# Kernel tuning notes

Hardware: AMD Instinct MI355X
Metric: run time of the kernel (lower is better)

The kernel has to match this reference:

```python
"""One inference step of a hybrid diffusion / flow-matching backbone: DEPTH interleaved layers.

Layer i uses token mixer (i mod 3): 0 = chunked gMLP spatial gating (chunks of 128 positions,
8 head groups), 1 = 2-D neighbourhood attention over the latent grid (min(8, ROWS) x 16 window,
learned 2-D relative position bias, QK-norm) with all context keys joined in one softmax,
2 = short gated convolution y = W_out(B * conv3(C * W_in x)). Every layer is followed by a
squared-ReLU MLP. Every sub-layer is pre-RMSNorm + adaLN (shift, scale, gate from SiLU(cond)
through a per-layer linear map); latent tokens use cond = c, context tokens use cond = c_ctx.
Context tokens read only context tokens; latent tokens read latents plus (in attention layers)
all context keys, taken from the cache in the denoising group.

Inputs:
  x_prompt (BATCH, SEQ, D_MODEL)               context tokens of new requests (group i)
  x_sample (DEC_BATCH, DEC_SEQ, D_MODEL)       noisy latent tokens (group ii), grid width GRID_W
  cache_k  (DEC_BATCH, N_B, PAST_LEN, N_HEADS, HEAD_DIM)  cached context keys (after QK-norm)
  cache_v  (DEC_BATCH, N_B, PAST_LEN, N_HEADS, HEAD_DIM)  cached context values
  c        (DEC_BATCH, D_MODEL)                conditioning of the denoising requests
  c_ctx    (D_MODEL,)                          learned context modulation vector
  followed by the weights.
Output tuple:
  y_prompt    (BATCH, SEQ, D_MODEL)
  y_sample    (DEC_BATCH, DEC_SEQ, D_MODEL)
  new_cache_k (BATCH, N_B, SEQ, N_HEADS, HEAD_DIM)
  new_cache_v (BATCH, N_B, SEQ, N_HEADS, HEAD_DIM)
"""
import jax
import jax.numpy as jnp
from jax import lax

D_MODEL = 1024
BATCH = 16
SEQ = 256
DEPTH = 4
DEC_BATCH = 8
DEC_SEQ = 1024
PAST_LEN = 512

GRID_W = 64
N_MIX = 3
N_A = (DEPTH + 2) // 3
N_B = (DEPTH + 1) // 3
N_C = DEPTH // 3
CHUNK = 128
A_HALF = 2 * D_MODEL
A_GROUPS = 8
N_HEADS = 16
HEAD_DIM = D_MODEL // N_HEADS
WIN_ROWS_MAX = 8
WIN_COLS = 16
CONV_W = 3
D_FF = 4 * D_MODEL
EPS = 1e-6


def rms_norm(x, g):
    xf = x.astype(jnp.float32)
    y = xf * lax.rsqrt(jnp.mean(xf * xf, axis=-1, keepdims=True) + EPS)
    return (y * g.astype(jnp.float32)).astype(x.dtype)


def modulation(cond, w, b):
    m = jax.nn.silu(cond) @ w + b
    return jnp.split(m[:, None, :], 6, axis=-1)


def modulate(h, shift, scale):
    return h * (1 + scale) + shift


def sq_relu_mlp(h, w1, w2):
    return jnp.square(jax.nn.relu(h @ w1)) @ w2


def chunk_gmlp(h, w_in, v_gain, ws, bs, w_out):
    b, l, _ = h.shape
    z = jax.nn.gelu(h @ w_in)
    u, v = jnp.split(z, 2, axis=-1)
    v = rms_norm(v, v_gain).reshape(b, l // CHUNK, CHUNK, A_GROUPS, A_HALF // A_GROUPS)
    s = jnp.einsum('gpq,bnqgc->bnpgc', ws, v) + bs.T[None, None, :, :, None]
    return (u * s.reshape(b, l, A_HALF)) @ w_out


def short_gated_conv(h, w_in, conv_w, conv_b, w_out):
    bg, cg, xt = jnp.split(h @ w_in, 3, axis=-1)
    z = cg * xt
    zc = lax.conv_general_dilated(z, conv_w[:, None, :], window_strides=(1,), padding=((1, 1),),
                                  dimension_numbers=('NWC', 'WIO', 'NWC'),
                                  feature_group_count=D_MODEL) + conv_b
    return (bg * zc) @ w_out


def qkv_heads(h, w_qkv, q_gain, k_gain):
    b, l, _ = h.shape
    qkv = (h @ w_qkv).reshape(b, l, 3, N_HEADS, HEAD_DIM)
    return rms_norm(qkv[:, :, 0], q_gain), rms_norm(qkv[:, :, 1], k_gain), qkv[:, :, 2]


def context_attention(q, k, v):
    b, l, _, _ = q.shape
    s = jnp.einsum('bqhd,bkhd->bhqk', q, k).astype(jnp.float32) * (HEAD_DIM ** -0.5)
    p = jax.nn.softmax(s, axis=-1).astype(v.dtype)
    return jnp.einsum('bhqk,bkhd->bqhd', p, v).reshape(b, l, D_MODEL)


def neighbourhood_attention(q, k, v, ck, cv, rpb):
    b, l, _, _ = q.shape
    rows = l // GRID_W
    wr = min(WIN_ROWS_MAX, rows)
    r = jnp.arange(rows)
    row_idx = jnp.clip(r - wr // 2, 0, rows - wr)[:, None] + jnp.arange(wr)[None, :]
    col = jnp.arange(GRID_W)
    col_start = jnp.clip(col - WIN_COLS // 2, 0, GRID_W - WIN_COLS)
    col_ok = (col[None, :] >= col_start[:, None]) & (col[None, :] < col_start[:, None] + WIN_COLS)
    rel_r = row_idx - r[:, None] + (WIN_ROWS_MAX - 1)
    rel_c = jnp.clip(col[None, :] - col[:, None] + (WIN_COLS - 1), 0, 2 * WIN_COLS - 2)
    bias = rpb[:, rel_r[:, None, :, None], rel_c[None, :, None, :]]
    bias = jnp.moveaxis(bias, 0, 1).astype(jnp.float32)
    qg = q.reshape(b, rows, GRID_W, N_HEADS, HEAD_DIM)
    k_band = k.reshape(b, rows, GRID_W, N_HEADS, HEAD_DIM)[:, row_idx]
    v_band = v.reshape(b, rows, GRID_W, N_HEADS, HEAD_DIM)[:, row_idx]
    scale = HEAD_DIM ** -0.5
    s_loc = jnp.einsum('brqhd,brikhd->brhqik', qg, k_band).astype(jnp.float32) * scale + bias
    s_loc = jnp.where(col_ok[:, None, :], s_loc, -jnp.inf)
    s_ctx = jnp.einsum('brqhd,bkhd->brhqk', qg, ck).astype(jnp.float32) * scale
    n_loc = wr * GRID_W
    s_all = jnp.concatenate([s_loc.reshape(b, rows, N_HEADS, GRID_W, n_loc), s_ctx], axis=-1)
    p = jax.nn.softmax(s_all, axis=-1).astype(v.dtype)
    p_loc = p[..., :n_loc].reshape(b, rows, N_HEADS, GRID_W, wr, GRID_W)
    o = (jnp.einsum('brhqik,brikhd->brqhd', p_loc, v_band)
         + jnp.einsum('brhqk,bkhd->brqhd', p[..., n_loc:], cv))
    return o.reshape(b, l, D_MODEL)


def setup_inputs(seed: int = 0) -> dict:
    key = jax.random.key(seed)
    ks = jax.random.split(key, 26)
    D = D_MODEL

    def nrm(k, shape, scale):
        return jax.random.normal(k, shape, jnp.float32) * scale

    return {
        'x_prompt': nrm(ks[0], (BATCH, SEQ, D), 1.0),
        'x_sample': nrm(ks[1], (DEC_BATCH, DEC_SEQ, D), 1.0),
        'cache_k': nrm(ks[2], (DEC_BATCH, N_B, PAST_LEN, N_HEADS, HEAD_DIM), 1.0),
        'cache_v': nrm(ks[3], (DEC_BATCH, N_B, PAST_LEN, N_HEADS, HEAD_DIM), 1.0),
        'c': nrm(ks[4], (DEC_BATCH, D), 1.0),
        'c_ctx': nrm(ks[5], (D,), 1.0),
        'norm_g': 1.0 + nrm(ks[6], (DEPTH, 2, D), 0.02),
        'ada_w': nrm(ks[7], (DEPTH, D, 6 * D), D ** -0.5),
        'ada_b': nrm(ks[8], (DEPTH, 6 * D), 0.02),
        'a_w_in': nrm(ks[9], (N_A, D, 2 * A_HALF), D ** -0.5),
        'a_v_gain': 1.0 + nrm(ks[10], (N_A, A_HALF), 0.02),
        'a_ws': nrm(ks[11], (N_A, A_GROUPS, CHUNK, CHUNK), CHUNK ** -0.5),
        'a_bs': 1.0 + nrm(ks[12], (N_A, A_GROUPS, CHUNK), 0.02),
        'a_w_out': nrm(ks[13], (N_A, A_HALF, D), A_HALF ** -0.5),
        'b_w_qkv': nrm(ks[14], (N_B, D, 3 * D), D ** -0.5),
        'b_q_gain': 1.0 + nrm(ks[15], (N_B, HEAD_DIM), 0.02),
        'b_k_gain': 1.0 + nrm(ks[16], (N_B, HEAD_DIM), 0.02),
        'b_rpb': nrm(ks[17], (N_B, N_HEADS, 2 * WIN_ROWS_MAX - 1, 2 * WIN_COLS - 1), 0.1),
        'b_w_o': nrm(ks[18], (N_B, D, D), D ** -0.5),
        'c_w_in': nrm(ks[19], (N_C, D, 3 * D), D ** -0.5),
        'c_conv_w': nrm(ks[20], (N_C, CONV_W, D), CONV_W ** -0.5),
        'c_conv_b': nrm(ks[21], (N_C, D), 0.02),
        'c_w_out': nrm(ks[22], (N_C, D, D), D ** -0.5),
        'ff_w1': nrm(ks[23], (DEPTH, D, D_FF), D ** -0.5),
        'ff_w2': nrm(ks[24], (DEPTH, D_FF, D), D_FF ** -0.5),
    }


def reference(x_prompt, x_sample, cache_k, cache_v, c, c_ctx, norm_g, ada_w, ada_b,
              a_w_in, a_v_gain, a_ws, a_bs, a_w_out,
              b_w_qkv, b_q_gain, b_k_gain, b_rpb, b_w_o,
              c_w_in, c_conv_w, c_conv_b, c_w_out, ff_w1, ff_w2):
    xp, xs = x_prompt, x_sample
    cp = jnp.broadcast_to(c_ctx, (xp.shape[0], c_ctx.shape[0]))
    new_k, new_v = [], []
    for i in range(DEPTH):
        kind, j = i % N_MIX, i // N_MIX
        mp = modulation(cp, ada_w[i], ada_b[i])
        ms = modulation(c, ada_w[i], ada_b[i])
        hp = modulate(rms_norm(xp, norm_g[i, 0]), mp[0], mp[1])
        hs = modulate(rms_norm(xs, norm_g[i, 0]), ms[0], ms[1])
        if kind == 0:
            op = chunk_gmlp(hp, a_w_in[j], a_v_gain[j], a_ws[j], a_bs[j], a_w_out[j])
            os_ = chunk_gmlp(hs, a_w_in[j], a_v_gain[j], a_ws[j], a_bs[j], a_w_out[j])
        elif kind == 1:
            qp, kp, vp = qkv_heads(hp, b_w_qkv[j], b_q_gain[j], b_k_gain[j])
            new_k.append(kp)
            new_v.append(vp)
            op = context_attention(qp, kp, vp) @ b_w_o[j]
            qs, ks_, vs = qkv_heads(hs, b_w_qkv[j], b_q_gain[j], b_k_gain[j])
            os_ = neighbourhood_attention(qs, ks_, vs, cache_k[:, j], cache_v[:, j], b_rpb[j]) @ b_w_o[j]
        else:
            op = short_gated_conv(hp, c_w_in[j], c_conv_w[j], c_conv_b[j], c_w_out[j])
            os_ = short_gated_conv(hs, c_w_in[j], c_conv_w[j], c_conv_b[j], c_w_out[j])
        xp = xp + mp[2] * op
        xs = xs + ms[2] * os_
        hp = modulate(rms_norm(xp, norm_g[i, 1]), mp[3], mp[4])
        hs = modulate(rms_norm(xs, norm_g[i, 1]), ms[3], ms[4])
        xp = xp + mp[5] * sq_relu_mlp(hp, ff_w1[i], ff_w2[i])
        xs = xs + ms[5] * sq_relu_mlp(hs, ff_w1[i], ff_w2[i])
    new_cache_k = jnp.stack(new_k, axis=1)
    new_cache_v = jnp.stack(new_v, axis=1)
    return (xp, xs, new_cache_k, new_cache_v)
```

## Files before the change

kernel.hip:

```cpp
#include <hip/hip_runtime.h>
#include <hip/hip_cooperative_groups.h>
#include <cstdio>
#include <cstdint>
namespace cg = cooperative_groups;

namespace pg8 {
#define PG8_LAS __attribute__((address_space(3)))
typedef unsigned short bf16_t;
typedef short bf16x8 __attribute__((ext_vector_type(8)));
typedef float f32x4 __attribute__((ext_vector_type(4)));
typedef unsigned u32x4 __attribute__((ext_vector_type(4)));
constexpr int BM = 256, BK = 64, HALF = 128, HTB = HALF * BK * 2  , STAGE_BYTES = 8 * HTB, NXCD = 8, WGM = 8;

__host__ __device__ __forceinline__ int lds_byte(int r, int c) { const int st = (r >> 4) * 2 + (c >> 5), rr = r & 15, cc = c & 31, ob = rr * 64 + cc * 2; return st * 1024 + (ob ^ (((ob >> 9) & 1) << 5)); }
__host__ __device__ __forceinline__ void stage_rc(int b, int& R, int& C) { const int st = b / 1024, sb = b % 1024, swz = sb ^ (((sb >> 9) & 1) << 5); R = (st >> 1) * 16 + swz / 64; C = (st & 1) * 32 + (swz % 64) / 2; }
__host__ __device__ __forceinline__ int perm32(int rho) { const int n = rho >> 4, i = rho & 15; return 8 * (i >> 2) + 4 * n + (i & 3); }

struct Unit { int pm, pn; };
struct Gemm { const bf16_t* A; const bf16_t* Bt; int M, N, K; };

struct StaticOrder {
    int nM, nN, nwg, G, c;
    __host__ __device__ void init(int M, int N, int G_, int c_) { nM = M / BM; nN = N / BM; nwg = nM * nN; G = G_; c = c_; }
    __host__ __device__ bool next(int i, Unit& u) const {
// ... 248 lines not shown
                float ss = 0.f;
#pragma unroll
                for (int bj = 0; bj < 2; ++bj)
#pragma unroll
                    for (int n = 0; n < 2; ++n) { const af4 v = acc[ai][bj][m][n]; ss += (v[0] * v[0] + v[1] * v[1]) + (v[2] * v[2] + v[3] * v[3]); }
                ss += __shfl_xor(ss, 16); ss += __shfl_xor(ss, 32);
                const float rstd = __builtin_amdgcn_rsqf(ss * (1.0f / 64.0f) + EPS);
#pragma unroll
                for (int bj = 0; bj < 2; ++bj) { f32x4 v0 = acc[ai][bj][m][0] * rstd * g[bj][0], v1 = acc[ai][bj][m][1] * rstd * g[bj][1];
                    v0 *= osc; v1 *= osc;
                    u32x4 w; w.x = cvt_pk_bf16(v0[0], v0[1]); w.y = cvt_pk_bf16(v0[2], v0[3]); w.z = cvt_pk_bf16(v1[0], v1[1]); w.w = cvt_pk_bf16(v1[2], v1[3]);
                    *(u32x4*)(dst + (size_t)row * D + col0 + 32 * bj) = w; } }
    }
};
struct EpiVTattn {
    static constexpr bool PERM = true, AFTER_DRAIN = false;
    bf16* O; float* ncv;
    __device__ __forceinline__ void operator()(ACC_T, const pg8::Unit& u, int wr, int wc, int fr, int fq) const {
        const int row0 = u.pm * 256 + wr * 64 + fr, col0 = u.pn * 256 + wc * 32 + 8 * fq;
#pragma unroll
        for (int ai = 0; ai < 2; ++ai)
#pragma unroll
            for (int m = 0; m < 4; ++m) { const int row = row0 + ai * 128 + m * 16; bf16* rowp = O + (size_t)row * T + col0;
#pragma unroll
                for (int bj = 0; bj < 2; ++bj) { const af4 v0 = acc[ai][bj][m][0], v1 = acc[ai][bj][m][1];
                    u32x4 w; w.x = cvt_pk_bf16(v0[0], v0[1]); w.y = cvt_pk_bf16(v0[2], v0[3]); w.z = cvt_pk_bf16(v1[0], v1[1]); w.w = cvt_pk_bf16(v1[2], v1[3]);
                    *(u32x4*)(rowp + bj * 128) = w; } }
    }
};
struct EpiConvIn {
    static constexpr bool PERM = true, AFTER_DRAIN = false;
    bf16* bg; bf16* z;
    __device__ __forceinline__ void operator()(ACC_T, const pg8::Unit& u, int wr, int wc, int fr, int fq) const {
        const int row0 = u.pm * 256 + wr * 64 + fr;
#pragma unroll
        for (int ai = 0; ai < 2; ++ai)
#pragma unroll
            for (int m = 0; m < 4; ++m) { const size_t row = (size_t)(row0 + ai * 128 + m * 16);
                if (u.pn < 4) {
#pragma unroll
                    for (int bj = 0; bj < 2; ++bj) { const af4 v0 = acc[ai][bj][m][0], v1 = acc[ai][bj][m][1];
                        u32x4 w; w.x = cvt_pk_bf16(v0[0], v0[1]); w.y = cvt_pk_bf16(v0[2], v0[3]); w.z = cvt_pk_bf16(v1[0], v1[1]); w.w = cvt_pk_bf16(v1[2], v1[3]);
                        *(u32x4*)(bg + row * D + u.pn * 256 + bj * 128 + wc * 32 + 8 * fq) = w; }
                } else {
                    const af4 v0 = acc[ai][0][m][0] * acc[ai][1][m][0], v1 = acc[ai][0][m][1] * acc[ai][1][m][1];
                    u32x4 w; w.x = cvt_pk_bf16(v0[0], v0[1]); w.y = cvt_pk_bf16(v0[2], v0[3]); w.z = cvt_pk_bf16(v1[0], v1[1]); w.w = cvt_pk_bf16(v1[2], v1[3]);
                    *(u32x4*)(z + row * D + (u.pn - 4) * 128 + wc * 32 + 8 * fq) = w; } }
    }
};
struct Args { const float* in[25]; float* out; unsigned char* ws; int ph_lo, ph_hi; };
enum { I_XP = 0, I_XS, I_CK, I_CV, I_C, I_CCTX, I_NORMG, I_ADAW, I_ADAB, I_AWIN, I_AVG, I_AWS, I_ABS, I_AWOUT, I_BWQKV, I_BQG, I_BKG, I_RPB, I_BWO, I_CWIN, I_CCW, I_CCB, I_CWOUT, I_FW1, I_FW2 };

#define LDS_WAIT() asm volatile("s_waitcnt lgkmcnt(0)" ::: "memory")
__device__ __forceinline__ float wave_sum(float v) {
#pragma unroll
    for (int o = 1; o < 64; o <<= 1) v += __shfl_xor(v, o);
    return v;
}
__device__ __forceinline__ int rowmap(int mode, int n) {
    if (mode == 1) { if (n >= 2048) return n; const int sect = n >> 10, hh = (n & 1023) >> 6, d = n & 63; return 256 * (sect * 4 + (hh >> 2)) + 128 * (d >> 5) + 32 * (hh & 3) + (d & 31); }
    if (mode == 2) { if (n < 1024) return n; const int s = (n >= 2048), ch = n - 1024 - 1024 * s; return 1024 + 256 * (ch >> 7) + 128 * s + (ch & 127); }
    return n;
}
__device__ __forceinline__ void transpose_item(const float* W, int K, int N, bf16* WT, int mode, LAS float* scr, int item, int lane) {
    const int nblk = N / 32, kb = item / nblk, nb = item % nblk, k0 = 64 * kb, n0 = 32 * nb;
#pragma unroll 8
    for (int i = 0; i < 32; ++i) { const int kk = 2 * i + (lane >> 5); scr[kk * 33 + (lane & 31)] = W[(size_t)(k0 + kk) * N + n0 + (lane & 31)]; }
    LDS_WAIT(); asm volatile("" ::: "memory");
    const int c = lane & 7; const int r0 = rowmap(mode, n0);
#pragma unroll
    for (int j = 0; j < 4; ++j) { const int n = (lane >> 3) + 8 * j; const LAS float* s = scr + (8 * c) * 33 + n;
        u32x4 o; o.x = cvt_pk_bf16(s[0 * 33], s[1 * 33]); o.y = cvt_pk_bf16(s[2 * 33], s[3 * 33]); o.z = cvt_pk_bf16(s[4 * 33], s[5 * 33]); o.w = cvt_pk_bf16(s[6 * 33], s[7 * 33]);
        *(u32x4*)(WT + (size_t)(r0 + n) * K + k0 + 8 * c) = o; }
    LDS_WAIT(); asm volatile("" ::: "memory");
}
__device__ __forceinline__ void p0_prologue(const Args& a, LAS unsigned char* lds, int tid, int lane, int wave, int G) {
    unsigned char* ws = a.ws;
    if ((int)blockIdx.x < 192) {
        LAS float* sc = (LAS float*)lds;
        LAS float* red = (LAS float*)(lds + 40960);
        for (int e = tid; e < NCOND * D; e += 512) { const int c = e >> 10, k = e & 1023; const float v = (c < 8) ? a.in[I_C][c * D + k] : a.in[I_CCTX][k]; sc[e] = v * __builtin_amdgcn_rcpf(1.0f + __builtin_amdgcn_exp2f(-LOG2E * v)); }
        __syncthreads();
        const int item = blockIdx.x, l = item / 48, n0 = (item % 48) * 128;
        const float* W = a.in[I_ADAW] + (size_t)l * D * MODW + n0 + 2 * lane;
        float acc0[NCOND], acc1[NCOND];
#pragma unroll
        for (int c = 0; c < NCOND; ++c) { acc0[c] = 0.f; acc1[c] = 0.f; }
        const int kbeg = wave * 128;
#pragma unroll 2
        for (int k = kbeg; k < kbeg + 128; k += 4) {
            const f32x2 w0 = *(const f32x2*)(W + (size_t)k * MODW), w1 = *(const f32x2*)(W + (size_t)(k + 1) * MODW), w2 = *(const f32x2*)(W + (size_t)(k + 2) * MODW), w3 = *(const f32x2*)(W + (size_t)(k + 3) * MODW);
#pragma unroll
            for (int c = 0; c < NCOND; ++c) { const f32x4 s = *(const LAS f32x4*)(sc + c * D + k);
                acc0[c] += s[0] * w0[0] + s[1] * w1[0] + s[2] * w2[0] + s[3] * w3[0]; acc1[c] += s[0] * w0[1] + s[1] * w1[1] + s[2] * w2[1] + s[3] * w3[1]; }
        }
#pragma unroll
        for (int c = 0; c < NCOND; ++c) { *(LAS f32x2*)(red + (wave * NCOND + c) * 128 + 2 * lane) = (f32x2){acc0[c], acc1[c]}; }
        __syncthreads();
        float* mod = (float*)(ws + WS_MOD);
        for (int e = tid; e < NCOND * 128; e += 512) { const int c = e >> 7, n = e & 127; float s = a.in[I_ADAB][l * MODW + n0 + n];
#pragma unroll
            for (int w = 0; w < 8; ++w) s += red[(w * NCOND + c) * 128 + n];
            mod[(size_t)(l * NCOND + c) * MODW + n0 + n] = s; }
        __syncthreads();
    }
    LAS float* scr = (LAS float*)(lds + wave * 16384);
    const int gw = blockIdx.x * 8 + wave, NGW = G * 8;
    constexpr int NIT = 28672;
    for (int it = gw; it < NIT; it += NGW) {
        int r = it;
#define TR(cnt, W, K, N, WT, mode) if (r < (cnt)) { transpose_item((W), (K), (N), (WT), (mode), scr, r, lane); continue; } r -= (cnt);
        TR(2048, a.in[I_AWIN], D, 4096, (bf16*)(ws + WS_WA_IN), 0)
        TR(2048, a.in[I_AWIN] + (size_t)D * 4096, D, 4096, (bf16*)(ws + WS_WA_IN + 8 * MiB), 0)
        TR(1024, a.in[I_AWOUT], AH, D, (bf16*)(ws + WS_WA_OUT), 0)
        TR(1024, a.in[I_AWOUT] + (size_t)AH * D, AH, D, (bf16*)(ws + WS_WA_OUT + 4 * MiB), 0)
        TR(1536, a.in[I_BWQKV], D, 3072, (bf16*)(ws + WS_WB_QKV), 1)
        TR(512, a.in[I_BWO], D, D, (bf16*)(ws + WS_WB_O), 0)
        TR(1536, a.in[I_CWIN], D, 3072, (bf16*)(ws + WS_WC_IN), 2)
        TR(512, a.in[I_CWOUT], D, D, (bf16*)(ws + WS_WC_OUT), 0)
        { const int l = r >> 11; if (l < 4) { transpose_item(a.in[I_FW1] + (size_t)l * D * FF, D, FF, (bf16*)(ws + WS_WF1 + (size_t)l * 8 * MiB), 0, scr, r & 2047, lane); continue; } r -= 8192; }
        { const int l = r >> 11; if (l < 4) { transpose_item(a.in[I_FW2] + (size_t)l * D * FF, FF, D, (bf16*)(ws + WS_WF2 + (size_t)l * 8 * MiB), 0, scr, r & 2047, lane); continue; } r -= 8192; }
        { const int b = r >> 8; transpose_item(a.in[I_CV] + (size_t)b * 512 * D, 512, D, (bf16*)(ws + WS_CVT) + (size_t)b * D * 512, 0, scr, r & 255, lane); }
#undef TR
    }
    { const f32x4* src = (const f32x4*)a.in[I_CK]; u32x4* dst = (u32x4*)(ws + WS_CKB);
      for (int e = blockIdx.x * 512 + tid; e < 8 * 512 * D / 8; e += G * 512) { const f32x4 v0 = src[2 * e], v1 = src[2 * e + 1];
          u32x4 w; w.x = cvt_pk_bf16(v0[0], v0[1]); w.y = cvt_pk_bf16(v0[2], v0[3]); w.z = cvt_pk_bf16(v1[0], v1[1]); w.w = cvt_pk_bf16(v1[2], v1[3]); dst[e] = w; } }
}
__device__ __forceinline__ void norm_phase(const Args& a, int l, int which, bool first, int lane, int wave, int G) {
    const float* g = a.in[I_NORMG] + (size_t)(l * 2 + which) * D;
    const float* mod = (const float*)(a.ws + WS_MOD) + (size_t)l * NCOND * MODW + which * 3 * D;
    bf16* H = (bf16*)(a.ws + WS_H);
    f32x4 gv[4];
#pragma unroll
    for (int j = 0; j < 4; ++j) gv[j] = *((const f32x4*)g + lane + 64 * j);
    for (int m = blockIdx.x * 8 + wave; m < T; m += G * 8) {
        const float* xr = first ? (m < TP ? a.in[I_XP] + (size_t)m * D : a.in[I_XS] + (size_t)(m - TP) * D) : a.out + (size_t)m * D;
        const float* mp = mod + (size_t)cond_of_row(m) * MODW;
        f32x4 v[4]; float s = 0.f;
#pragma unroll
        for (int j = 0; j < 4; ++j) { v[j] = *((const f32x4*)xr + lane + 64 * j); s += (v[j][0] * v[j][0] + v[j][1] * v[j][1]) + (v[j][2] * v[j][2] + v[j][3] * v[j][3]); }
        if (first) {
#pragma unroll
            for (int j = 0; j < 4; ++j) *((f32x4*)(a.out + (size_t)m * D) + lane + 64 * j) = v[j]; }
        const float rstd = __builtin_amdgcn_rsqf(wave_sum(s) * (1.0f / D) + EPS);
        u32x2* o8 = (u32x2*)(H + (size_t)m * D) + lane;
#pragma unroll
        for (int j = 0; j < 4; ++j) { const f32x4 sh = *((const f32x4*)mp + lane + 64 * j), scl = *((const f32x4*)(mp + D) + lane + 64 * j);
            const f32x4 y = (v[j] * rstd * gv[j]) * (scl + 1.0f) + sh;
            u32x2 w; w.x = cvt_pk_bf16(y[0], y[1]); w.y = cvt_pk_bf16(y[2], y[3]); o8[64 * j] = w; }
    }
}
#define MFMA32(a, b, c) __builtin_amdgcn_mfma_f32_32x32x16_bf16((a), (b), (c), 0, 0, 0)
__device__ __forceinline__ void gating_phase(const Args& a, int j, LAS unsigned char* lds, int tid, int lane, int wave, int G) {
    const bf16* U = (const bf16*)(a.ws + WS_BUF1); const bf16* VT = U + (size_t)T * AH; bf16* Aout = (bf16*)(a.ws + WS_BUF2);
    const float* part = (const float*)(a.ws + WS_PART);
    const float* wsm = a.in[I_AWS] + (size_t)j * 8 * 128 * 128; const float* bsm = a.in[I_ABS] + (size_t)j * 8 * 128; const float* gain = a.in[I_AVG] + (size_t)j * AH;
    LAS unsigned char* Al = lds;
    LAS float* rq = (LAS float*)(lds + 36864);
    LAS float* bsl = (LAS float*)(lds + 36864 + 512);
    const int l31 = lane & 31, hf = lane >> 5;
    for (int unit = blockIdx.x; unit < 768; unit += G) {
        const int chunk = unit >> 3, g = unit & 7, t0 = chunk * 128;
        if (tid < 128) { const f32x4* pp = (const f32x4*)(part + (size_t)(t0 + tid) * 16); const f32x4 p0 = pp[0], p1 = pp[1], p2 = pp[2], p3 = pp[3];
            const float s = ((p0[0] + p0[1]) + (p0[2] + p0[3])) + ((p1[0] + p1[1]) + (p1[2] + p1[3])) + ((p2[0] + p2[1]) + (p2[2] + p2[3])) + ((p3[0] + p3[1]) + (p3[2] + p3[3]));
            rq[tid] = __builtin_amdgcn_rsqf(s * (1.0f / AH) + EPS); bsl[tid] = bsm[g * 128 + tid]; }
        __syncthreads();
        { const int p = tid >> 2, q0 = (tid & 3) * 32; const float* src = wsm + ((size_t)g * 128 + p) * 128 + q0;
#pragma unroll
          for (int c = 0; c < 4; ++c) { const f32x4 w0 = *(const f32x4*)(src + 8 * c), w1 = *(const f32x4*)(src + 8 * c + 4); const f32x4 r0 = *(const LAS f32x4*)(rq + q0 + 8 * c), r1 = *(const LAS f32x4*)(rq + q0 + 8 * c + 4);
              u32x4 w; w.x = cvt_pk_bf16(w0[0] * r0[0], w0[1] * r0[1]); w.y = cvt_pk_bf16(w0[2] * r0[2], w0[3] * r0[3]); w.z = cvt_pk_bf16(w1[0] * r1[0], w1[1] * r1[1]); w.w = cvt_pk_bf16(w1[2] * r1[2], w1[3] * r1[3]);
              *(LAS u32x4*)(Al + p * 272 + (q0 + 8 * c) * 2) = w; } }
        __syncthreads();
        const int ch = g * 256 + wave * 32 + l31;
        const bf16* vp = VT + (size_t)ch * T + t0 + 8 * hf;
        bf16x8 bfr[8];
#pragma unroll
        for (int ks = 0; ks < 8; ++ks) bfr[ks] = *(const bf16x8*)(vp + 16 * ks);
        f32x16 acc[4];
#pragma unroll
        for (int mt = 0; mt < 4; ++mt) {
#pragma unroll
            for (int i = 0; i < 16; ++i) acc[mt][i] = 0.f;
#pragma unroll
            for (int ks = 0; ks < 8; ++ks) { const bf16x8 af = *(const LAS bf16x8*)(Al + (32 * mt + l31) * 272 + (16 * ks + 8 * hf) * 2); acc[mt] = MFMA32(af, bfr[ks], acc[mt]); }
        }
        const float gn = gain[ch];
#pragma unroll
        for (int mt = 0; mt < 4; ++mt)
#pragma unroll
            for (int i = 0; i < 16; ++i) { const int p = 32 * mt + 8 * (i >> 2) + 4 * hf + (i & 3); const size_t off = (size_t)(t0 + p) * AH + ch;
                const float s = acc[mt][i] * gn + bsl[p]; const float uu = bf2f(U[off]);
                Aout[off] = (bf16)(cvt_pk_bf16(uu * s, 0.f) & 0xffffu); }
        __syncthreads();
    }
}
__device__ __forceinline__ void conv_phase(const Args& a, int j, int lane, int wave, int G) {
    const bf16* BG = (const bf16*)(a.ws + WS_BUF1); const bf16* Z = BG + (size_t)T * D; bf16* A2 = (bf16*)(a.ws + WS_BUF2);
    const float* cw = a.in[I_CCW] + (size_t)j * 3 * D; const float* cb = a.in[I_CCB] + (size_t)j * D;
    for (int m = blockIdx.x * 8 + wave; m < T; m += G * 8) {
        const int tpos = m < TP ? (m & 255) : ((m - TP) & 1023), L = m < TP ? 256 : 1024;
        const bool hasp = tpos > 0, hasn = tpos < L - 1;
#pragma unroll
        for (int hh = 0; hh < 2; ++hh) { const int ch = 8 * lane + 512 * hh;
            const bf16x8 zc = *(const bf16x8*)(Z + (size_t)m * D + ch), bgv = *(const bf16x8*)(BG + (size_t)m * D + ch);
            bf16x8 zp = zc, zn = zc; if (hasp) zp = *(const bf16x8*)(Z + (size_t)(m - 1) * D + ch); if (hasn) zn = *(const bf16x8*)(Z + (size_t)(m + 1) * D + ch);
            float r[8];
#pragma unroll
            for (int e = 0; e < 8; ++e) { float v = cb[ch + e] + bf2f((unsigned short)zc[e]) * cw[D + ch + e];
                if (hasp) v += bf2f((unsigned short)zp[e]) * cw[ch + e]; if (hasn) v += bf2f((unsigned short)zn[e]) * cw[2 * D + ch + e];
                r[e] = v * bf2f((unsigned short)bgv[e]); }
            u32x4 w; w.x = cvt_pk_bf16(r[0], r[1]); w.y = cvt_pk_bf16(r[2], r[3]); w.z = cvt_pk_bf16(r[4], r[5]); w.w = cvt_pk_bf16(r[6], r[7]);
            *(u32x4*)(A2 + (size_t)m * D + ch) = w; }
    }
}
constexpr int AT_KP = 144, AT_VP = 136, AT_KB = 64 * AT_KP, AT_STAGE = 64 * AT_KP + 64 * AT_VP, AT_BUF0 = 2048;
template <bool LOCAL>
__device__ __forceinline__ void attn_stage(const bf16x8 (&qf)[4], const LAS unsigned char* kl, const LAS unsigned char* vl, f32x16& o0, f32x16& o1, float& mrun, float& lsum,
                                           const LAS float* rp, int cq, int cs, int l31, int hf) {
    f32x16 s0, s1;
#pragma unroll
    for (int i = 0; i < 16; ++i) { s0[i] = 0.f; s1[i] = 0.f; }
    const LAS unsigned char* kp = kl + l31 * AT_KP + hf * 16;
#pragma unroll
    for (int ks = 0; ks < 4; ++ks) { const bf16x8 ka = *(const LAS bf16x8*)(kp + ks * 32), kb = *(const LAS bf16x8*)(kp + 32 * AT_KP + ks * 32);
        s0 = MFMA32(ka, qf[ks], s0); s1 = MFMA32(kb, qf[ks], s1); }
    if (LOCAL) {
#pragma unroll
        for (int tl = 0; tl < 2; ++tl) {
            const int d0 = 32 * tl + 4 * hf - cq + 15, e0 = 32 * tl + 4 * hf - cs;
            float bias[16];
#pragma unroll
            for (int i = 0; i < 16; ++i) { int idx = d0 + 8 * (i >> 2) + (i & 3); idx = idx < 0 ? 0 : (idx > 30 ? 30 : idx); bias[i] = rp[idx]; }
            asm volatile("" : "+v"(bias[0]), "+v"(bias[1]), "+v"(bias[2]), "+v"(bias[3]), "+v"(bias[4]), "+v"(bias[5]), "+v"(bias[6]), "+v"(bias[7]),
                              "+v"(bias[8]), "+v"(bias[9]), "+v"(bias[10]), "+v"(bias[11]), "+v"(bias[12]), "+v"(bias[13]), "+v"(bias[14]), "+v"(bias[15]));
#pragma unroll
            for (int i = 0; i < 16; ++i) { const bool ok = (unsigned)(e0 + 8 * (i >> 2) + (i & 3)) < 16u;
                if (tl == 0) s0[i] = ok ? s0[i] + bias[i] : -INFINITY; else s1[i] = ok ? s1[i] + bias[i] : -INFINITY; }
        }
    }
    float mx = fmaxf(s0[0], s1[0]);
#pragma unroll
    for (int i = 1; i < 16; ++i) mx = fmaxf(mx, fmaxf(s0[i], s1[i]));
    mx = fmaxf(mx, __shfl_xor(mx, 32));
    const float mn = fmaxf(mrun, mx), sc = __builtin_amdgcn_exp2f(mrun - mn); mrun = mn;
    float ps = 0.f;
#pragma unroll
    for (int i = 0; i < 16; ++i) { s0[i] = __builtin_amdgcn_exp2f(s0[i] - mn); s1[i] = __builtin_amdgcn_exp2f(s1[i] - mn); ps += s0[i] + s1[i]; }
    lsum = lsum * sc + ps; o0 *= sc; o1 *= sc;
    bf16x8 pb[4];
    { u32x4 w; w.x = cvt_pk_bf16(s0[0], s0[1]); w.y = cvt_pk_bf16(s0[2], s0[3]); w.z = cvt_pk_bf16(s0[4], s0[5]); w.w = cvt_pk_bf16(s0[6], s0[7]); pb[0] = __builtin_bit_cast(bf16x8, w);
      w.x = cvt_pk_bf16(s0[8], s0[9]); w.y = cvt_pk_bf16(s0[10], s0[11]); w.z = cvt_pk_bf16(s0[12], s0[13]); w.w = cvt_pk_bf16(s0[14], s0[15]); pb[1] = __builtin_bit_cast(bf16x8, w);
      w.x = cvt_pk_bf16(s1[0], s1[1]); w.y = cvt_pk_bf16(s1[2], s1[3]); w.z = cvt_pk_bf16(s1[4], s1[5]); w.w = cvt_pk_bf16(s1[6], s1[7]); pb[2] = __builtin_bit_cast(bf16x8, w);
      w.x = cvt_pk_bf16(s1[8], s1[9]); w.y = cvt_pk_bf16(s1[10], s1[11]); w.z = cvt_pk_bf16(s1[12], s1[13]); w.w = cvt_pk_bf16(s1[14], s1[15]); pb[3] = __builtin_bit_cast(bf16x8, w); }
    const LAS unsigned char* vp = vl + l31 * AT_VP + hf * 8;
#pragma unroll
    for (int c = 0; c < 4; ++c) {
        const s16x4 a0 = *(const LAS s16x4*)(vp + c * 32), a1 = *(const LAS s16x4*)(vp + c * 32 + 16);
        const s16x4 b0 = *(const LAS s16x4*)(vp + 32 * AT_VP + c * 32), b1 = *(const LAS s16x4*)(vp + 32 * AT_VP + c * 32 + 16);
        o0 = MFMA32(__builtin_shufflevector(a0, a1, 0, 1, 2, 3, 4, 5, 6, 7), pb[c], o0);
        o1 = MFMA32(__builtin_shufflevector(b0, b1, 0, 1, 2, 3, 4, 5, 6, 7), pb[c], o1); }
}
__device__ __forceinline__ void attn_phase(const Args& a, LAS unsigned char* lds, int tid, int lane, int wave, int G) {
    const bf16* Q = (const bf16*)(a.ws + WS_BUF1); const bf16* Kb = Q + (size_t)T * D; const bf16* VT = Kb + (size_t)T * D;
    const bf16* CKB = (const bf16*)(a.ws + WS_CKB); const bf16* CVT = (const bf16*)(a.ws + WS_CVT);
    bf16* O = (bf16*)(a.ws + WS_BUF2);
    LAS float* rpl = (LAS float*)lds;
    const int l31 = lane & 31, hf = lane >> 5;
    { float* nck = a.out + (size_t)T * D; float* ncv = nck + (size_t)TP * D;
      for (int e = blockIdx.x * 512 + tid; e < TP * D / 8; e += G * 512) { const bf16x8 v = *((const bf16x8*)Kb + e); f32x4 lo, hi;
#pragma unroll
          for (int i = 0; i < 4; ++i) { lo[i] = bf2f((unsigned short)v[i]); hi[i] = bf2f((unsigned short)v[4 + i]); }
          *((f32x4*)nck + 2 * e) = lo; *((f32x4*)nck + 2 * e + 1) = hi; }
      LAS float* scr = (LAS float*)(lds + 2048 + wave * 8704);
      for (int item = blockIdx.x * 8 + wave; item < 2048; item += G * 8) { const int ch0 = (item >> 6) * 32, tok0 = (item & 63) * 64;
#pragma unroll 4
          for (int i = 0; i < 16; ++i) { const int cr = 2 * i + hf; const unsigned w = *(const unsigned*)(VT + (size_t)(ch0 + cr) * T + tok0 + 2 * l31);
              scr[(2 * l31) * 33 + cr] = __uint_as_float(w << 16); scr[(2 * l31 + 1) * 33 + cr] = __uint_as_float(w & 0xffff0000u); }
          LDS_WAIT(); asm volatile("" ::: "memory");
#pragma unroll 4
          for (int i = 0; i < 32; ++i) { const int tr = 2 * i + hf; ncv[(size_t)(tok0 + tr) * D + ch0 + l31] = scr[tr * 33 + l31]; }
          LDS_WAIT(); asm volatile("" ::: "memory"); } }
    const int srow = tid >> 3, schunk = tid & 7;
    for (int unit = blockIdx.x; unit < 768; unit += G) {
        int qrow, h, ns, b, r = 0, rlo = 0, tb = 0, cq = 0, cs = 0, start = 0;
        const bool nat = unit < 512;
        f32x16 o0, o1;
#pragma unroll
        for (int i = 0; i < 16; ++i) { o0[i] = 0.f; o1[i] = 0.f; }
        float mrun = -1e30f, lsum = 0.f;
        __syncthreads();
        if (nat) {
            b = unit >> 6; h = (unit >> 2) & 15; r = 4 * (unit & 3) + (wave >> 1); const int half = wave & 1;
            if (tid < 465) rpl[tid] = a.in[I_RPB][h * 465 + tid] * LOG2E;
            tb = TP + b * 1024; qrow = tb + r * 64 + 32 * half + l31;
            start = r - 4; start = start < 0 ? 0 : (start > 8 ? 8 : start);
            cq = 32 * half + l31; cs = cq - 8; cs = cs < 0 ? 0 : (cs > 48 ? 48 : cs);
            rlo = 4 * (unit & 3) - 4; rlo = rlo < 0 ? 0 : (rlo > 8 ? 8 : rlo); int rhi = 4 * (unit & 3) + 3 - 4; rhi = (rhi < 0 ? 0 : (rhi > 8 ? 8 : rhi)) + 7;
            ns = 8 + (rhi - rlo + 1);
        } else { b = (unit - 512) >> 4; h = (unit - 512) & 15; qrow = b * 256 + 32 * wave + l31; ns = 4; }
        bf16x8 qf[4];
        { const bf16* qp = Q + (size_t)qrow * D + h * 64 + 8 * hf;
#pragma unroll
          for (int ks = 0; ks < 4; ++ks) qf[ks] = *(const bf16x8*)(qp + 16 * ks); }
        u32x4 kr, vr;
#define AT_ISSUE(st) do { const bf16* ks_; const bf16* vs_; \
            if (!nat) { ks_ = Kb + (size_t)(b * 256 + 64 * (st) + srow) * D + h * 64 + 8 * schunk; vs_ = VT + (size_t)(h * 64 + srow) * T + b * 256 + 64 * (st) + 8 * schunk; } \
            else if ((st) < 8) { ks_ = CKB + (size_t)(b * 512 + 64 * (st) + srow) * D + h * 64 + 8 * schunk; vs_ = CVT + (size_t)(b * D + h * 64 + srow) * 512 + 64 * (st) + 8 * schunk; } \
            else { const int t0_ = tb + (rlo + (st) - 8) * 64; ks_ = Kb + (size_t)(t0_ + srow) * D + h * 64 + 8 * schunk; vs_ = VT + (size_t)(h * 64 + srow) * T + t0_ + 8 * schunk; } \
            kr = *(const u32x4*)ks_; vr = *(const u32x4*)vs_; } while (0)
        AT_ISSUE(0);
        for (int st = 0; st < ns; ++st) {
            LAS unsigned char* buf = lds + AT_BUF0 + (st & 1) * AT_STAGE;
            *(LAS u32x4*)(buf + srow * AT_KP + schunk * 16) = kr;
            *(LAS u32x2*)(buf + AT_KB + srow * AT_VP + schunk * 16) = (u32x2){vr.x, vr.y}; *(LAS u32x2*)(buf + AT_KB + srow * AT_VP + schunk * 16 + 8) = (u32x2){vr.z, vr.w};
            if (st + 1 < ns) AT_ISSUE(st + 1);
            __syncthreads();
            if (!nat || st < 8) attn_stage<false>(qf, buf, buf + AT_KB, o0, o1, mrun, lsum, rpl, 0, 0, l31, hf);
            else { const int rr = rlo + st - 8; if (rr >= start && rr < start + 8) attn_stage<true>(qf, buf, buf + AT_KB, o0, o1, mrun, lsum, rpl + (rr - r + 7) * 31, cq, cs, l31, hf); }
        }
#undef AT_ISSUE
        const float inv = 1.0f / (lsum + __shfl_xor(lsum, 32));
        bf16* op = O + (size_t)qrow * D + h * 64 + 4 * hf;
#pragma unroll
        for (int b4 = 0; b4 < 4; ++b4) {
            u32x2 w; w.x = cvt_pk_bf16(o0[4 * b4] * inv, o0[4 * b4 + 1] * inv); w.y = cvt_pk_bf16(o0[4 * b4 + 2] * inv, o0[4 * b4 + 3] * inv); *(u32x2*)(op + 8 * b4) = w;
            w.x = cvt_pk_bf16(o1[4 * b4] * inv, o1[4 * b4 + 1] * inv); w.y = cvt_pk_bf16(o1[4 * b4 + 2] * inv, o1[4 * b4 + 3] * inv); *(u32x2*)(op + 32 + 8 * b4) = w; }
    }
}
#define XB_TMO      128
#define XB_XCNT(j)  (256  + 64 * (j))
#define XB_XSUB(j)  (1280 + 64 * (j))
#define XB_XGEN(j)  (2304 + 64 * (j))
#define XB_TOP      3328
#define XB_TOPGEN   3392
#define XCD_BAR_WORDS 3456
#define XB_SPIN_CAP (1u << 18)

__device__ __forceinline__ unsigned xb_ld(unsigned* p)              { return __hip_atomic_load(p, __ATOMIC_RELAXED, __HIP_MEMORY_SCOPE_AGENT); }
__device__ __forceinline__ unsigned xb_add(unsigned* p, unsigned v) { return __hip_atomic_fetch_add(p, v, __ATOMIC_RELAXED, __HIP_MEMORY_SCOPE_AGENT); }
__device__ __forceinline__ unsigned xb_xcc_id() { return (unsigned)__builtin_amdgcn_s_getreg((3 << 11) | 20) & 0xFu; }
#define XB_SPIN(cond, bar) do { unsigned _sp = 0; while (cond) { __builtin_amdgcn_s_sleep(1); \
    if ((++_sp & 255u) == 0u) { if (xb_ld(&(bar)[XB_TMO])) break; if (_sp > XB_SPIN_CAP) { atomicAdd(&(bar)[XB_TMO], 1u); break; } } } } while (0)

struct XcdBarrier {
    unsigned* bar; unsigned x;
    volatile LAS unsigned* st;
};

__device__ __forceinline__ XcdBarrier xcd_barrier_post(unsigned* bar, volatile LAS unsigned* st) {
    XcdBarrier b; b.bar = bar; b.x = xb_xcc_id(); b.st = st;
    if (threadIdx.x == 0) (void)xb_add(&bar[XB_XCNT(b.x)], 1u);
    return b;
}
__device__ __forceinline__ void xcd_barrier_complete(unsigned* bar, unsigned x, unsigned& nloc, unsigned& nx) {
    const unsigned G = gridDim.x * gridDim.y * gridDim.z;
    unsigned sum, cnt, mine, sp = 0u;
    for (;;) {
        sum = 0u; cnt = 0u; mine = 0u;
#pragma unroll
        for (unsigned j = 0; j < 16; ++j) { const unsigned c = xb_ld(&bar[XB_XCNT(j)]); sum += c; cnt += (c > 0u) ? 1u : 0u; mine = (j == x) ? c : mine; }
        if (sum == G) break;
        __builtin_amdgcn_s_sleep(1);
        if ((++sp & 255u) == 0u) { if (xb_ld(&bar[XB_TMO])) break; if (sp > XB_SPIN_CAP) { atomicAdd(&bar[XB_TMO], 1u); break; } }
    }
    nloc = mine > 0u ? mine : 1u; nx = cnt > 0u ? cnt : 1u;
}

__device__ __forceinline__ void xcd_barrier(const XcdBarrier& b) {
    asm volatile("s_waitcnt vmcnt(0)" ::: "memory");
    __syncthreads();
    if (threadIdx.x == 0) {
        unsigned* bar = b.bar;
        __builtin_amdgcn_s_waitcnt(0);
        unsigned nloc = b.st[0], nx = b.st[1];
        if (nloc == 0u) { xcd_barrier_complete(bar, b.x, nloc, nx); b.st[0] = nloc; b.st[1] = nx; }
        const unsigned old = xb_add(&bar[XB_XSUB(b.x)], 1u);
        const unsigned gen = old / nloc;
        if (old + 1u == (gen + 1u) * nloc) {
            __builtin_amdgcn_fence(__ATOMIC_RELEASE, "agent");
            asm volatile("s_waitcnt vmcnt(0)" ::: "memory");
            const unsigned og = xb_add(&bar[XB_TOP], 1u);
            const unsigned tg = og / nx;
            if (og + 1u == (tg + 1u) * nx) xb_add(&bar[XB_TOPGEN], 1u);
            else XB_SPIN(xb_ld(&bar[XB_TOPGEN]) == tg, bar);
            __builtin_amdgcn_fence(__ATOMIC_ACQUIRE, "agent");
            xb_add(&bar[XB_XGEN(b.x)], 1u);
            asm volatile("s_waitcnt vmcnt(0)" ::: "memory");
        } else {
            XB_SPIN(xb_ld(&bar[XB_XGEN(b.x)]) == gen, bar);
            __builtin_amdgcn_fence(__ATOMIC_ACQUIRE, "agent");
            asm volatile("s_waitcnt vmcnt(0)" ::: "memory");
        }
    }
    __syncthreads();
}


struct EpiU {
    static constexpr bool PERM = true, AFTER_DRAIN = false;
    int type; int ldc; bf16* b0; bf16* b1; const float* f0; const float* f1; float* o0;
    __device__ __forceinline__ void operator()(ACC_T, const pg8::Unit& u, int wr_, int wc_, int fr_, int fq_) const {
        int wr = wr_, wc = wc_, fr = fr_, fq = fq_; asm volatile("" : "+s"(wr), "+s"(wc), "+v"(fr), "+v"(fq));
        switch (type) {
            case 0: { EpiAct<1> E{b0, ldc}; E(acc, u, wr, wc, fr, fq); } break;
            case 1: { EpiAct<2> E{b0, ldc}; E(acc, u, wr, wc, fr, fq); } break;
            case 2: { EpiVT E{b0, o0}; E(acc, u, wr, wc, fr, fq); } break;
            case 3: { EpiRes E{o0, f0}; E(acc, u, wr, wc, fr, fq); } break;
            case 4: { EpiQK E{b0, b1, f0, f1, o0}; E(acc, u, wr, wc, fr, fq); } break;
            case 5: { EpiVTattn E{b0, o0}; E(acc, u, wr, wc, fr, fq); } break;
            default: { EpiConvIn E{b0, b1}; E(acc, u, wr, wc, fr, fq); } break;
        }
    }
};
#ifndef DUP
#define DUP 0
#endif
#ifndef DUPK
#define DUPK 7
#endif
constexpr size_t WS_SCR = 296 * MiB;
#ifndef EN
#define EN 0xffff
#endif
__global__ void __launch_bounds__(512, 2) fwd_kernel(Args a) {
    extern __shared__ __attribute__((aligned(16))) unsigned char lds_raw[];
    LAS unsigned char* lds = (LAS unsigned char*)lds_raw;
    cg::grid_group grid = cg::this_grid();
    const int G = gridDim.x;
    unsigned char* ws = a.ws;
    if (threadIdx.x < 16) ((LAS unsigned*)(lds + 131072 + 64))[threadIdx.x] = 0u;
    if (blockIdx.x == 0) for (int i = threadIdx.x; i < XCD_BAR_WORDS; i += 512) ((unsigned*)(ws + WS_CTL))[i] = 0u;
    __syncthreads();
    XcdBarrier xb; xb.bar = (unsigned*)(ws + WS_CTL); xb.x = 0; xb.st = (volatile LAS unsigned*)(lds + 131072 + 64);
    for (int ph = a.ph_lo; ph < a.ph_hi; ++ph) {
        const int sdup = ph == 0 ? 0 : 1 + (ph - 1) % 7;
        int nrep = (((DUP >> sdup) & 1) && ((DUPK >> (ph == 0 ? 0 : ((ph - 1) / 7) % 3)) & 1)) ? 2 : 1; asm volatile("" : "+s"(nrep));
#pragma clang loop unroll(disable)
        for (int rep = 0; rep < nrep; ++rep) {
        int tid = threadIdx.x; asm volatile("" : "+v"(tid));
        const int lane = tid & 63, wave = __builtin_amdgcn_readfirstlane(tid >> 6);
        bf16* H = (bf16*)(ws + WS_H); bf16* B1 = (bf16*)(ws + WS_BUF1); bf16* B2 = (bf16*)(ws + WS_BUF2);
        if (ph == 0) { if (EN & 1) p0_prologue(a, lds, tid, lane, wave, G); }
        else {
            const int l = (ph - 1) / 7, s = (ph - 1) % 7, kind = l % 3, j = l / 3;
            const float* modl = (const float*)(ws + WS_MOD) + (size_t)l * NCOND * MODW;
            if (s == 0 || s == 4) { if (EN & 2) norm_phase(a, l, s == 4, ph == 1, lane, wave, G); }
            else if (s == 2) {
                if (kind == 0) { if (EN & 512) gating_phase(a, j, lds, tid, lane, wave, G); }
                else if (kind == 1) { if (EN & 1024) attn_phase(a, lds, tid, lane, wave, G); }
                else { if (EN & 2048) conv_phase(a, j, lane, wave, G); }
            } else if (EN & 4) {
                for (int gi = 0; gi < 2; ++gi) {
                    const bf16* A = H; const bf16* Bt; int M = T, N, K = D, shift = 0; EpiU E{};
                    if (s == 5) { if (gi) break; Bt = (const bf16*)(ws + WS_WF1 + (size_t)l * 8 * MiB); N = FF; E.type = 1; E.b0 = B1; E.ldc = FF; }
                    else if (s == 6) { if (gi) break; A = B1; Bt = (const bf16*)(ws + WS_WF2 + (size_t)l * 8 * MiB); N = D; K = FF; E.type = 3; E.o0 = (nrep == 2 && rep == 0) ? (float*)(ws + WS_SCR) : a.out; E.f0 = modl + 5 * D; }
                    else if (s == 3) { if (gi) break; A = B2; Bt = (const bf16*)(ws + (kind == 0 ? WS_WA_OUT + (size_t)j * 4 * MiB : (kind == 1 ? WS_WB_O : WS_WC_OUT))); N = D; K = kind == 0 ? AH : D; E.type = 3; E.o0 = (nrep == 2 && rep == 0) ? (float*)(ws + WS_SCR) : a.out; E.f0 = modl + 2 * D; }
                    else if (kind == 0) { const bf16* W = (const bf16*)(ws + WS_WA_IN + (size_t)j * 8 * MiB);
                        if (gi == 0) { Bt = W; N = AH; E.type = 0; E.b0 = B1; E.ldc = AH; }
                        else { A = W + (size_t)AH * D; Bt = H; M = AH; N = T; shift = 128; E.type = 2; E.b0 = B1 + (size_t)T * AH; E.o0 = (float*)(ws + WS_PART); } }
                    else if (kind == 1) { const bf16* W = (const bf16*)(ws + WS_WB_QKV);
                        if (gi == 0) { Bt = W; N = 2048; E.type = 4; E.b0 = B1; E.b1 = B1 + (size_t)T * D; E.f0 = a.in[I_BQG] + j * 64; E.f1 = a.in[I_BKG] + j * 64; E.o0 = a.out + (size_t)T * D; }
                        else { A = W + (size_t)2048 * D; Bt = H; M = D; N = T; shift = 128; E.type = 5; E.b0 = B1 + (size_t)2 * T * D; E.o0 = a.out + (size_t)T * D + (size_t)TP * D; } }
                    else { if (gi) break; Bt = (const bf16*)(ws + WS_WC_IN); N = 3072; E.type = 6; E.b0 = B1; E.b1 = B1 + (size_t)T * D; }
                    pg8::Gemm g{A, Bt, M, N, K}; pg8::StaticOrder S; S.init(M, N, G, (int)((blockIdx.x + shift) % G));
                    pg8::gemm_phase<EpiU, pg8::StaticOrder, true, true>(lds, g, S, E);
                }
            }
        }
        }
        if (ph + 1 < a.ph_hi) {
            if (ph == a.ph_lo) { grid.sync(); xb = xcd_barrier_post((unsigned*)(ws + WS_CTL), (volatile LAS unsigned*)(lds + 131072 + 64)); }
            else { xcd_barrier(xb); if (DUP & 256) xcd_barrier(xb); }
        }
    }
}

#ifndef N_LAUNCH_MODE
#define N_LAUNCH_MODE 1
#endif
extern "C" void kernel_launch(void* const* d_in, const int* in_sizes, int n_in, void* d_out, int out_size, void* d_ws, size_t ws_size, hipStream_t stream) {
    static int grid = 0;
    if (grid == 0) {
        if (n_in != 25 || ws_size < WS_END) { fprintf(stderr, "kernel_launch: unexpected n_in %d or ws_size %zu\n", n_in, ws_size); grid = -1; return; }
        int dev = 0, cus = 0, per_cu = 0;
        hipGetDevice(&dev); hipDeviceGetAttribute(&cus, hipDeviceAttributeMultiprocessorCount, dev);
        if (hipFuncSetAttribute((const void*)fwd_kernel, hipFuncAttributeMaxDynamicSharedMemorySize, LDS_BYTES) != hipSuccess) { fprintf(stderr, "kernel_launch: hipFuncSetAttribute failed\n"); grid = -1; return; }
        if (hipOccupancyMaxActiveBlocksPerMultiprocessor(&per_cu, (const void*)fwd_kernel, 512, LDS_BYTES) != hipSuccess || per_cu < 1) { fprintf(stderr, "kernel_launch: occupancy query says %d\n", per_cu); per_cu = 1; }
        (void)hipGetLastError();
        grid = cus * per_cu;
        fprintf(stderr, "kernel_launch: grid %d (cus %d x %d)\n", grid, cus, per_cu);
    }
    if (grid < 0) return;
    Args a{};
    for (int i = 0; i < 25; ++i) a.in[i] = (const float*)d_in[i];
    a.out = (float*)d_out; a.ws = (unsigned char*)d_ws;
#if N_LAUNCH_MODE == 1
    a.ph_lo = 0; a.ph_hi = NPHASE;
    void* args[] = {&a};
    hipError_t e = hipLaunchCooperativeKernel((const void*)fwd_kernel, dim3(grid), dim3(512), args, LDS_BYTES, stream);
    if (e != hipSuccess) fprintf(stderr, "cooperative launch failed: %s (grid %d)\n", hipGetErrorString(e), grid);
#else
    for (int ph = 0; ph < NPHASE; ++ph) { a.ph_lo = ph; a.ph_hi = ph + 1; hipLaunchKernelGGL(fwd_kernel, dim3(grid), dim3(512), LDS_BYTES, stream, a); }
#endif
}
```

Measured before the change: 2.065 ms.

## Rework gMLP gating with 16x16 MFMA, vectorized epilogue, and sliding-window conv

The gating phase now uses 16x16x32 MFMA tiles so each lane owns 8 contiguous output channels. That makes the U read and the Aout write 16-byte vector accesses instead of scalar bf16 stores. LDS is double-buffered by iteration parity, which removes the trailing barrier, and the V fragments are prefetched before the first barrier. The conv phase assigns each thread a 12-row strip of one 8-channel slice: conv weights are loaded once per strip and the Z neighbours are reused across rows as a sliding window. The risks are extra LDS use and a changed MFMA fragment mapping, which must exactly match the permuted channel layout.

```diff
diff --git a/kernel.hip b/kernel.hip
--- a/kernel.hip
+++ b/kernel.hip
@@ -424,19 +424,28 @@
     }
 }
 #define MFMA32(a, b, c) __builtin_amdgcn_mfma_f32_32x32x16_bf16((a), (b), (c), 0, 0, 0)
+#define MFMA16(a, b, c) __builtin_amdgcn_mfma_f32_16x16x32_bf16((a), (b), (c), 0, 0, 0)
 __device__ __forceinline__ void gating_phase(const Args& a, int j, LAS unsigned char* lds, int tid, int lane, int wave, int G) {
     const bf16* U = (const bf16*)(a.ws + WS_BUF1); const bf16* VT = U + (size_t)T * AH; bf16* Aout = (bf16*)(a.ws + WS_BUF2);
     const float* part = (const float*)(a.ws + WS_PART);
     const float* wsm = a.in[I_AWS] + (size_t)j * 8 * 128 * 128; const float* bsm = a.in[I_ABS] + (size_t)j * 8 * 128; const float* gain = a.in[I_AVG] + (size_t)j * AH;
-    LAS unsigned char* Al = lds;
-    LAS float* rq = (LAS float*)(lds + 36864);
-    LAS float* bsl = (LAS float*)(lds + 36864 + 512);
-    const int l31 = lane & 31, hf = lane >> 5;
-    for (int unit = blockIdx.x; unit < 768; unit += G) {
+    const int fr = lane & 15, fq = lane >> 4;
+    int it = 0;
+    for (int unit = blockIdx.x; unit < 768; unit += G, ++it) {
+        LAS unsigned char* Al = lds + (it & 1) * 36864;
+        LAS float* rq = (LAS float*)(lds + 73728 + (it & 1) * 1024);
+        LAS float* bsl = rq + 128;
         const int chunk = unit >> 3, g = unit & 7, t0 = chunk * 128;
         if (tid < 128) { const f32x4* pp = (const f32x4*)(part + (size_t)(t0 + tid) * 16); const f32x4 p0 = pp[0], p1 = pp[1], p2 = pp[2], p3 = pp[3];
             const float s = ((p0[0] + p0[1]) + (p0[2] + p0[3])) + ((p1[0] + p1[1]) + (p1[2] + p1[3])) + ((p2[0] + p2[1]) + (p2[2] + p2[3])) + ((p3[0] + p3[1]) + (p3[2] + p3[3]));
             rq[tid] = __builtin_amdgcn_rsqf(s * (1.0f / AH) + EPS); bsl[tid] = bsm[g * 128 + tid]; }
+        const int cb = g * 256 + wave * 32;
+        bf16x8 afr[2][4];
+#pragma unroll
+        for (int n = 0; n < 2; ++n) { const bf16* vp = VT + (size_t)(cb + 8 * (fr >> 2) + 4 * n + (fr & 3)) * T + t0 + 8 * fq;
+#pragma unroll
+            for (int ks = 0; ks < 4; ++ks) afr[n][ks] = *(const bf16x8*)(vp + 32 * ks); }
+        const f32x4 g0 = *(const f32x4*)(gain + cb + 8 * fq), g1 = *(const f32x4*)(gain + cb + 8 * fq + 4);
         __syncthreads();
         { const int p = tid >> 2, q0 = (tid & 3) * 32; const float* src = wsm + ((size_t)g * 128 + p) * 128 + q0;
 #pragma unroll
@@ -444,46 +453,48 @@
               u32x4 w; w.x = cvt_pk_bf16(w0[0] * r0[0], w0[1] * r0[1]); w.y = cvt_pk_bf16(w0[2] * r0[2], w0[3] * r0[3]); w.z = cvt_pk_bf16(w1[0] * r1[0], w1[1] * r1[1]); w.w = cvt_pk_bf16(w1[2] * r1[2], w1[3] * r1[3]);
               *(LAS u32x4*)(Al + p * 272 + (q0 + 8 * c) * 2) = w; } }
         __syncthreads();
-        const int ch = g * 256 + wave * 32 + l31;
-        const bf16* vp = VT + (size_t)ch * T + t0 + 8 * hf;
-        bf16x8 bfr[8];
-#pragma unroll
-        for (int ks = 0; ks < 8; ++ks) bfr[ks] = *(const bf16x8*)(vp + 16 * ks);
-        f32x16 acc[4];
-#pragma unroll
-        for (int mt = 0; mt < 4; ++mt) {
-#pragma unroll
-            for (int i = 0; i < 16; ++i) acc[mt][i] = 0.f;
-#pragma unroll
-            for (int ks = 0; ks < 8; ++ks) { const bf16x8 af = *(const LAS bf16x8*)(Al + (32 * mt + l31) * 272 + (16 * ks + 8 * hf) * 2); acc[mt] = MFMA32(af, bfr[ks], acc[mt]); }
-        }
-        const float gn = gain[ch];
-#pragma unroll
-        for (int mt = 0; mt < 4; ++mt)
-#pragma unroll
-            for (int i = 0; i < 16; ++i) { const int p = 32 * mt + 8 * (i >> 2) + 4 * hf + (i & 3); const size_t off = (size_t)(t0 + p) * AH + ch;
-                const float s = acc[mt][i] * gn + bsl[p]; const float uu = bf2f(U[off]);
-                Aout[off] = (bf16)(cvt_pk_bf16(uu * s, 0.f) & 0xffffu); }
-        __syncthreads();
-    }
-}
-__device__ __forceinline__ void conv_phase(const Args& a, int j, int lane, int wave, int G) {
+#pragma unroll 2
+        for (int pt = 0; pt < 8; ++pt) { const int p = pt * 16 + fr;
+            const size_t off = (size_t)(t0 + p) * AH + cb + 8 * fq;
+            const bf16x8 uv = *(const bf16x8*)(U + off);
+            pg8::f32x4 acc0 = {0.f, 0.f, 0.f, 0.f}, acc1 = {0.f, 0.f, 0.f, 0.f};
+#pragma unroll
+            for (int ks = 0; ks < 4; ++ks) { const bf16x8 bfr = *(const LAS bf16x8*)(Al + p * 272 + (32 * ks + 8 * fq) * 2);
+                acc0 = MFMA16(afr[0][ks], bfr, acc0); acc1 = MFMA16(afr[1][ks], bfr, acc1); }
+            const float bsv = bsl[p];
+            float r[8];
+#pragma unroll
+            for (int i = 0; i < 4; ++i) { r[i] = (acc0[i] * g0[i] + bsv) * bf2f((unsigned short)uv[i]); r[4 + i] = (acc1[i] * g1[i] + bsv) * bf2f((unsigned short)uv[4 + i]); }
+            u32x4 w; w.x = cvt_pk_bf16(r[0], r[1]); w.y = cvt_pk_bf16(r[2], r[3]); w.z = cvt_pk_bf16(r[4], r[5]); w.w = cvt_pk_bf16(r[6], r[7]);
+            *(u32x4*)(Aout + off) = w; }
+    }
+}
+__device__ __forceinline__ void conv_phase(const Args& a, int j, int tid, int G) {
     const bf16* BG = (const bf16*)(a.ws + WS_BUF1); const bf16* Z = BG + (size_t)T * D; bf16* A2 = (bf16*)(a.ws + WS_BUF2);
     const float* cw = a.in[I_CCW] + (size_t)j * 3 * D; const float* cb = a.in[I_CCB] + (size_t)j * D;
-    for (int m = blockIdx.x * 8 + wave; m < T; m += G * 8) {
-        const int tpos = m < TP ? (m & 255) : ((m - TP) & 1023), L = m < TP ? 256 : 1024;
-        const bool hasp = tpos > 0, hasn = tpos < L - 1;
-#pragma unroll
-        for (int hh = 0; hh < 2; ++hh) { const int ch = 8 * lane + 512 * hh;
-            const bf16x8 zc = *(const bf16x8*)(Z + (size_t)m * D + ch), bgv = *(const bf16x8*)(BG + (size_t)m * D + ch);
-            bf16x8 zp = zc, zn = zc; if (hasp) zp = *(const bf16x8*)(Z + (size_t)(m - 1) * D + ch); if (hasn) zn = *(const bf16x8*)(Z + (size_t)(m + 1) * D + ch);
+    for (int id = blockIdx.x * 512 + tid; id < (T / 12) * 128; id += G * 512) {
+        const int ch = (id & 127) * 8, m0 = (id >> 7) * 12;
+        f32x4 w0[2], w1[2], w2[2], bb[2];
+#pragma unroll
+        for (int q = 0; q < 2; ++q) { w0[q] = *(const f32x4*)(cw + ch + 4 * q); w1[q] = *(const f32x4*)(cw + D + ch + 4 * q); w2[q] = *(const f32x4*)(cw + 2 * D + ch + 4 * q); bb[q] = *(const f32x4*)(cb + ch + 4 * q); }
+        const bf16x8 zero = {0, 0, 0, 0, 0, 0, 0, 0};
+        bf16x8 zp = zero, zc = *(const bf16x8*)(Z + (size_t)m0 * D + ch);
+        { const int tpos = m0 < TP ? (m0 & 255) : ((m0 - TP) & 1023); if (tpos > 0) zp = *(const bf16x8*)(Z + (size_t)(m0 - 1) * D + ch); }
+#pragma unroll 4
+        for (int i = 0; i < 12; ++i) { const int m = m0 + i;
+            const int tpos = m < TP ? (m & 255) : ((m - TP) & 1023), L = m < TP ? 256 : 1024;
+            bf16x8 znl = zero; if (m + 1 < T) znl = *(const bf16x8*)(Z + (size_t)(m + 1) * D + ch);
+            const bf16x8 zn = (tpos < L - 1) ? znl : zero;
+            const bf16x8 bgv = *(const bf16x8*)(BG + (size_t)m * D + ch);
+            if (tpos == 0) zp = zero;
             float r[8];
 #pragma unroll
-            for (int e = 0; e < 8; ++e) { float v = cb[ch + e] + bf2f((unsigned short)zc[e]) * cw[D + ch + e];
-                if (hasp) v += bf2f((unsigned short)zp[e]) * cw[ch + e]; if (hasn) v += bf2f((unsigned short)zn[e]) * cw[2 * D + ch + e];
+            for (int e = 0; e < 8; ++e) { const int q = e >> 2, c = e & 3;
+                const float v = bb[q][c] + bf2f((unsigned short)zp[e]) * w0[q][c] + bf2f((unsigned short)zc[e]) * w1[q][c] + bf2f((unsigned short)zn[e]) * w2[q][c];
                 r[e] = v * bf2f((unsigned short)bgv[e]); }
             u32x4 w; w.x = cvt_pk_bf16(r[0], r[1]); w.y = cvt_pk_bf16(r[2], r[3]); w.z = cvt_pk_bf16(r[4], r[5]); w.w = cvt_pk_bf16(r[6], r[7]);
-            *(u32x4*)(A2 + (size_t)m * D + ch) = w; }
+            *(u32x4*)(A2 + (size_t)m * D + ch) = w;
+            zp = zc; zc = znl; }
     }
 }
 constexpr int AT_KP = 144, AT_VP = 136, AT_KB = 64 * AT_KP, AT_STAGE = 64 * AT_KP + 64 * AT_VP, AT_BUF0 = 2048;
@@ -721,7 +732,7 @@
             else if (s == 2) {
                 if (kind == 0) { if (EN & 512) gating_phase(a, j, lds, tid, lane, wave, G); }
                 else if (kind == 1) { if (EN & 1024) attn_phase(a, lds, tid, lane, wave, G); }
-                else { if (EN & 2048) conv_phase(a, j, lane, wave, G); }
+                else { if (EN & 2048) conv_phase(a, j, tid, G); }
             } else if (EN & 4) {
                 for (int gi = 0; gi < 2; ++gi) {
                     const bf16* A = H; const bf16* Bt; int M = T, N, K = D, shift = 0; EpiU E{};
```

After: 1.906 ms. -7.7%, faster.
